# Optimization experiments

Hardware: AMD Instinct MI355X
Metric: run time of the kernel (lower is better)

## Reference

```python
"""One layer of a hybrid autoregressive decoder trunk.

Layer (sandwich RMSNorm around every sub-layer, macaron half-step FFNs):
  x = x + 1/2 * PostNorm(SwiGLU_1(PreNorm(x)))
  x = x +       PostNorm(Mixer(PreNorm(x)))
  x = x + 1/2 * PostNorm(SwiGLU_2(PreNorm(x)))
Mixer = parallel head groups (Hymba style) behind ONE combined input projection:
  columns [0:512)     -> multi-scale causal pooling mixer (PoolFormer style), 4 channel groups,
                         trailing windows 2/4/8/16 via cumulative sums, minus the token,
                         per-group linear map, per-channel scale
  columns [512:1280)  -> sliding-window (128) GQA with per-head attention sinks (gpt-oss style),
                         8 query heads / 2 kv heads, head_dim 64, partial rotary (first 16 dims,
                         theta 500000), computed in banded 128-query blocks
  each group output is RMS-normalised, concatenated (1024 wide) and mapped by ONE output projection.
Inputs: x (BATCH, SEQ, D_MODEL) float32, positions (BATCH, SEQ) int32, per-layer weights stacked on a
leading DEPTH axis. Output: (BATCH, SEQ, D_MODEL).
"""
import jax, jax.numpy as jnp
from jax import lax

D_MODEL = 1024
BATCH = 4
SEQ = 8192
DEPTH = 1

POOL_WINDOWS = (2, 4, 8, 16)
POOL_WIDTH = D_MODEL // 2
POOL_GROUP = POOL_WIDTH // len(POOL_WINDOWS)
HEAD_DIM = 64
N_HEADS = (D_MODEL // 2) // HEAD_DIM
N_KV_HEADS = 2
ATTN_WIDTH = N_HEADS * HEAD_DIM
KV_WIDTH = N_KV_HEADS * HEAD_DIM
WINDOW = 128
BLOCK = 128
ROPE_THETA = 500000.0
ROT_DIM = HEAD_DIM // 4
MIX_WIDTH = POOL_WIDTH + ATTN_WIDTH
IN_WIDTH = POOL_WIDTH + ATTN_WIDTH + 2 * KV_WIDTH
D_FF = 2816
EPS = 1e-6
NEG_INF = -1e30


def rms_norm(x, g):
    xf = x.astype(jnp.float32)
    y = xf * lax.rsqrt(jnp.mean(xf * xf, axis=-1, keepdims=True) + EPS)
    return (y * g.astype(jnp.float32)).astype(x.dtype)


def swiglu(h, w_gu, w_down):
    gate, up = jnp.split(h @ w_gu, 2, axis=-1)
    return (jax.nn.silu(gate) * up) @ w_down


def pool_mix(u, w_pool, pool_scale):
    B, S, C = u.shape
    uf = u.astype(jnp.float32)
    cs = jnp.concatenate([jnp.zeros((B, 1, C), jnp.float32), jnp.cumsum(uf, axis=1)], axis=1)
    t = jnp.arange(S)
    outs = []
    for g, w in enumerate(POOL_WINDOWS):
        lo, hi = g * POOL_GROUP, (g + 1) * POOL_GROUP
        start = jnp.maximum(t + 1 - w, 0)
        cnt = (t + 1 - start).astype(jnp.float32)
        csg = cs[:, :, lo:hi]
        mean = (csg[:, 1:] - csg[:, start]) / cnt[None, :, None]
        outs.append(mean - uf[:, :, lo:hi])
    d = jnp.stack(outs, axis=2).astype(u.dtype)
    y = jnp.einsum('bsgc,gcd->bsgd', d, w_pool).reshape(B, S, POOL_WIDTH)
    return y * pool_scale


def apply_partial_rope(x, cos, sin):
    half = ROT_DIM // 2
    x1, x2 = x[..., :half], x[..., half:ROT_DIM]
    rot = jnp.concatenate([x1 * cos - x2 * sin, x2 * cos + x1 * sin], axis=-1)
    return jnp.concatenate([rot, x[..., ROT_DIM:]], axis=-1)


def swa_with_sinks(q, k, v, sinks):
    B, S = q.shape[0], q.shape[1]
    nb = S // BLOCK
    G = N_HEADS // N_KV_HEADS
    qb = q.reshape(B, nb, BLOCK, N_KV_HEADS, G, HEAD_DIM)
    pad = ((0, 0), (BLOCK, 0), (0, 0), (0, 0))
    kp = jnp.pad(k, pad).reshape(B, nb + 1, BLOCK, N_KV_HEADS, HEAD_DIM)
    vp = jnp.pad(v, pad).reshape(B, nb + 1, BLOCK, N_KV_HEADS, HEAD_DIM)
    kb = jnp.concatenate([kp[:, :-1], kp[:, 1:]], axis=2)
    vb = jnp.concatenate([vp[:, :-1], vp[:, 1:]], axis=2)
    s = jnp.einsum('bnqkgd,bnjkd->bnkgqj', qb, kb,
                   preferred_element_type=jnp.float32) * (HEAD_DIM ** -0.5)
    qi = jnp.arange(BLOCK)[:, None]
    kj = jnp.arange(2 * BLOCK)[None, :]
    diff = qi + BLOCK - kj
    band = (diff >= 0) & (diff < WINDOW)
    key_abs = jnp.arange(nb)[:, None] * BLOCK - BLOCK + kj
    valid = band[None] & (key_abs >= 0)[:, None, :]
    s = jnp.where(valid[None, :, None, None], s, NEG_INF)
    sink = jnp.broadcast_to(sinks.astype(jnp.float32).reshape(1, 1, N_KV_HEADS, G, 1, 1),
                            s.shape[:-1] + (1,))
    p = jax.nn.softmax(jnp.concatenate([s, sink], axis=-1), axis=-1)[..., :-1]
    o = jnp.einsum('bnkgqj,bnjkd->bnqkgd', p.astype(v.dtype), vb)
    return o.reshape(B, S, ATTN_WIDTH)


def token_mixer(h, cos, sin, w_in, w_pool, pool_scale, sinks, g_pool, g_attn, w_out):
    B, S, _ = h.shape
    z = h @ w_in
    u = z[..., :POOL_WIDTH]
    q = z[..., POOL_WIDTH:MIX_WIDTH].reshape(B, S, N_HEADS, HEAD_DIM)
    k = z[..., MIX_WIDTH:MIX_WIDTH + KV_WIDTH].reshape(B, S, N_KV_HEADS, HEAD_DIM)
    v = z[..., MIX_WIDTH + KV_WIDTH:].reshape(B, S, N_KV_HEADS, HEAD_DIM)
    pool_out = pool_mix(u, w_pool, pool_scale)
    q = apply_partial_rope(q, cos, sin)
    k = apply_partial_rope(k, cos, sin)
    attn_out = swa_with_sinks(q, k, v, sinks)
    y = jnp.concatenate([rms_norm(pool_out, g_pool), rms_norm(attn_out, g_attn)], axis=-1)
    return y @ w_out


def setup_inputs(seed: int = 0) -> dict:
    key = jax.random.key(seed)
    ks = jax.random.split(key, 24)
    f32 = jnp.float32

    def w(k, shape, fan_in):
        return jax.random.normal(k, shape, f32) * fan_in ** -0.5

    def gain(k, n):
        return 1.0 + 0.05 * jax.random.normal(k, (DEPTH, n), f32)

    x = jax.random.normal(ks[0], (BATCH, SEQ, D_MODEL), f32)
    offset = jax.random.randint(ks[1], (BATCH, 1), 0, 4096, jnp.int32)
    positions = offset + jnp.arange(SEQ, dtype=jnp.int32)[None, :]
    return {
        "x": x,
        "positions": positions,
        "ffn1_pre": gain(ks[2], D_MODEL),
        "ffn1_w_gu": w(ks[3], (DEPTH, D_MODEL, 2 * D_FF), D_MODEL),
        "ffn1_w_down": w(ks[4], (DEPTH, D_FF, D_MODEL), D_FF),
        "ffn1_post": gain(ks[5], D_MODEL),
        "mix_pre": gain(ks[6], D_MODEL),
        "w_in": w(ks[7], (DEPTH, D_MODEL, IN_WIDTH), D_MODEL),
        "w_pool": w(ks[8], (DEPTH, len(POOL_WINDOWS), POOL_GROUP, POOL_GROUP), POOL_GROUP),
        "pool_scale": 0.5 + 0.05 * jax.random.normal(ks[9], (DEPTH, POOL_WIDTH), f32),
        "sinks": 0.5 * jax.random.normal(ks[10], (DEPTH, N_HEADS), f32),
        "g_pool": gain(ks[11], POOL_WIDTH),
        "g_attn": gain(ks[12], ATTN_WIDTH),
        "w_out": w(ks[13], (DEPTH, MIX_WIDTH, D_MODEL), MIX_WIDTH),
        "mix_post": gain(ks[14], D_MODEL),
        "ffn2_pre": gain(ks[15], D_MODEL),
        "ffn2_w_gu": w(ks[16], (DEPTH, D_MODEL, 2 * D_FF), D_MODEL),
        "ffn2_w_down": w(ks[17], (DEPTH, D_FF, D_MODEL), D_FF),
        "ffn2_post": gain(ks[18], D_MODEL),
    }


def reference(x, positions, ffn1_pre, ffn1_w_gu, ffn1_w_down, ffn1_post,
              mix_pre, w_in, w_pool, pool_scale, sinks, g_pool, g_attn, w_out, mix_post,
              ffn2_pre, ffn2_w_gu, ffn2_w_down, ffn2_post):
    inv_freq = ROPE_THETA ** (-jnp.arange(0, ROT_DIM, 2, dtype=jnp.float32) / ROT_DIM)
    ang = positions.astype(jnp.float32)[..., None] * inv_freq
    cos = jnp.cos(ang)[:, :, None, :].astype(x.dtype)
    sin = jnp.sin(ang)[:, :, None, :].astype(x.dtype)
    for l in range(DEPTH):
        h = swiglu(rms_norm(x, ffn1_pre[l]), ffn1_w_gu[l], ffn1_w_down[l])
        x = x + 0.5 * rms_norm(h, ffn1_post[l])
        h = token_mixer(rms_norm(x, mix_pre[l]), cos, sin, w_in[l], w_pool[l], pool_scale[l],
                        sinks[l], g_pool[l], g_attn[l], w_out[l])
        x = x + rms_norm(h, mix_post[l])
        h = swiglu(rms_norm(x, ffn2_pre[l]), ffn2_w_gu[l], ffn2_w_down[l])
        x = x + 0.5 * rms_norm(h, ffn2_post[l])
    return x
```

## Files before the change

kernel.hip:

```cpp
#include <hip/hip_runtime.h>
#include <hip/hip_cooperative_groups.h>
#include <cstdio>
#include <cstdint>
namespace cg = cooperative_groups;
namespace pg8 {
#define PG8_LAS __attribute__((address_space(3)))
typedef unsigned short bf16_t;
typedef short bf16x8 __attribute__((ext_vector_type(8)));
typedef float f32x4 __attribute__((ext_vector_type(4)));
typedef unsigned u32x4 __attribute__((ext_vector_type(4)));
constexpr int BM = 256, BK = 64, HALF = 128, HTB = HALF * BK * 2  , STAGE_BYTES = 8 * HTB, NXCD = 8, WGM = 8;

__host__ __device__ __forceinline__ int lds_byte(int r, int c) { const int st = (r >> 4) * 2 + (c >> 5), rr = r & 15, cc = c & 31, ob = rr * 64 + cc * 2; return st * 1024 + (ob ^ (((ob >> 9) & 1) << 5)); }
__host__ __device__ __forceinline__ void stage_rc(int b, int& R, int& C) { const int st = b / 1024, sb = b % 1024, swz = sb ^ (((sb >> 9) & 1) << 5); R = (st >> 1) * 16 + swz / 64; C = (st & 1) * 32 + (swz % 64) / 2; }
__host__ __device__ __forceinline__ int perm32(int rho) { const int n = rho >> 4, i = rho & 15; return 8 * (i >> 2) + 4 * n + (i & 3); }

struct Unit { int pm, pn; };
struct Gemm { const bf16_t* A; const bf16_t* Bt; int M, N, K; };

struct StaticOrder {
    int nM, nN, nwg, G, c;
    __host__ __device__ void init(int M, int N, int G_, int c_) { nM = M / BM; nN = N / BM; nwg = nM * nN; G = G_; c = c_; }
    __host__ __device__ bool next(int i, Unit& u) const {
        const long L = (long)i * G + c; if (L >= nwg) return false;
// ... 226 lines not shown
#undef PG8_BAR
#undef PG8_SCHED
}
}
constexpr int BATCH = 4, SEQ = 8192, D = 1024, M = BATCH * SEQ, FF = 2816, NGU = 2 * FF, NIN = 1280, NBLK = M / 128, NB_SEQ = SEQ / 128;
constexpr float EPS = 1e-6f;
constexpr float QSCALE = 0.125f * 1.4426950408889634f;
constexpr float LOG2E = 1.4426950408889634f;
constexpr int NWAVES = 8, NTHREADS = 512;
constexpr size_t MiB = 1u << 20;
constexpr size_t WS_WGU1 = 0, WS_WGU2 = 11 * MiB, WS_WD1 = 22 * MiB, WS_WD2 = 28 * MiB, WS_WIN = 34 * MiB, WS_WOUT = 37 * MiB, WS_WPOOL = 39 * MiB, WS_CS = 40 * MiB;
constexpr size_t WS_CTL = 46 * MiB, CTL_BYTES = 16384, WS_RA = 47 * MiB;
constexpr size_t WS_A = 48 * MiB, WS_HD = 112 * MiB, WS_H = 176 * MiB, WS_Z = 176 * MiB, WS_VT = 256 * MiB, WS_Y = 264 * MiB, WS_XR = 352 * MiB, WS_END = 416 * MiB;
static_assert((size_t)NGU * D * 2 <= 11 * MiB && (size_t)D * FF * 2 <= 6 * MiB && (size_t)NIN * D * 2 <= 3 * MiB && (size_t)M * 16 * 4 <= 8 * MiB, "ws map");
static_assert(WS_Z + (size_t)M * NIN * 2 <= WS_VT && WS_VT + (size_t)M * 128 * 2 <= WS_Y && WS_Y + (size_t)M * D * 2 <= WS_END && WS_H + (size_t)M * FF * 2 <= WS_XR && WS_XR + (size_t)M * D * 2 <= WS_END, "ws map 2");
constexpr int LDS_BYTES = 163840;
constexpr int KL_OFF = 0, KL_PITCH = 144, VL_OFF = 36864, VL_PITCH = 520, UL_OFF = 70144, UL_PITCH = 272, UL_ROWS = 143, DL_OFF = UL_OFF + 38912, DL_PITCH = 272;
constexpr int RAL_OFF = DL_OFF + 34816, ASTG_OFF = RAL_OFF + 512, MISC_OFF = ASTG_OFF + 16384;
static_assert(UL_ROWS * UL_PITCH <= 38912 && MISC_OFF >= 131072 && MISC_OFF + 128 <= LDS_BYTES && ASTG_OFF % 16 == 0 && DL_OFF % 16 == 0, "LDS map");

#define LAS __attribute__((address_space(3)))
typedef unsigned short bf16;
typedef unsigned u32x4 __attribute__((ext_vector_type(4)));
typedef unsigned u32x2 __attribute__((ext_vector_type(2)));
typedef float f32x4 __attribute__((ext_vector_type(4)));
typedef float f32x16 __attribute__((ext_vector_type(16)));
typedef short bf16x8 __attribute__((ext_vector_type(8)));
using pg8::cvtpk;
__device__ __forceinline__ float bflo(unsigned w) { return __uint_as_float(w << 16); }
__device__ __forceinline__ float bfhi(unsigned w) { return __uint_as_float(w & 0xffff0000u); }
__device__ __forceinline__ float wave_sum(float v) {
#pragma unroll
    for (int o = 1; o < 64; o <<= 1) v += __shfl_xor(v, o);
    return v;
}
__device__ __forceinline__ float half_sum32(float v) {
#pragma unroll
    for (int o = 1; o < 32; o <<= 1) v += __shfl_xor(v, o);
    return v;
}
__device__ __forceinline__ int crow(int r, int hi) { return (r & 3) + 8 * (r >> 2) + 4 * hi; }

struct Args {
    const float* x; const int* pos;
    const float *ffn1_pre, *ffn1_wgu, *ffn1_wd, *ffn1_post, *mix_pre, *w_in, *w_pool, *pool_scale, *sinks, *g_pool, *g_attn, *w_out, *mix_post, *ffn2_pre, *ffn2_wgu, *ffn2_wd, *ffn2_post;
    float* out; unsigned char* ws; int ph_lo, ph_hi;
};

__device__ __forceinline__ int dest_row(int mode, int n) {
    if (mode == 1) { return n < FF ? ((n >> 7) * 256 + (n & 127)) : ((((n - FF) >> 7) * 256) + 128 + ((n - FF) & 127)); }
    if (mode == 2) { if (n >= 512 && n < 1152) { const int d = n & 63; const int p = (d >= 4 && d < 8) ? d + 4 : ((d >= 8 && d < 12) ? d - 4 : d); return (n - d) + p; } return n; }
    return n;
}
__device__ __forceinline__ void transpose_item(const float* W, int K, int N, bf16* WT, int mode, LAS float* scr, int item, int lane, const float* gk = nullptr) {
    const int nblk = N / 32, kb = item / nblk, nb = item % nblk, k0 = 64 * kb, n0 = 32 * nb;
#pragma unroll 8
    for (int i = 0; i < 32; ++i) { const int kk = 2 * i + (lane >> 5); const float gg = gk ? gk[k0 + kk] : 1.0f; scr[kk * 33 + (lane & 31)] = W[(size_t)(k0 + kk) * N + n0 + (lane & 31)] * gg; }
    asm volatile("s_waitcnt lgkmcnt(0)" ::: "memory");
    const int c = lane & 7;
#pragma unroll
    for (int j = 0; j < 4; ++j) { const int n = (lane >> 3) + 8 * j; const LAS float* s = scr + (8 * c) * 33 + n;
        u32x4 o; o.x = cvtpk(s[0 * 33], s[1 * 33]); o.y = cvtpk(s[2 * 33], s[3 * 33]); o.z = cvtpk(s[4 * 33], s[5 * 33]); o.w = cvtpk(s[6 * 33], s[7 * 33]);
        *(u32x4*)(WT + (size_t)dest_row(mode, n0 + n) * K + k0 + 8 * c) = o; }
    asm volatile("s_waitcnt lgkmcnt(0)" ::: "memory");
}
__device__ __forceinline__ void sincos_f(float a, float& sn, float& cn) {
    const double ad = (double)a; const double q = __builtin_rint(ad * 0.63661977236758134308);
    const float r = (float)__builtin_fma(-q, 1.57079632679489661923, ad); const int qi = ((int)q) & 3;
    const float z = r * r;
    const float s = r + r * z * (-1.6666654611e-1f + z * (8.3321608736e-3f + z * (-1.9515295891e-4f)));
    const float c = 1.0f - 0.5f * z + z * z * (4.166664568298827e-2f + z * (-1.388731625493765e-3f + z * 2.443315711809948e-5f));
    sn = (qi == 0) ? s : (qi == 1) ? c : (qi == 2) ? -s : -c;
    cn = (qi == 0) ? c : (qi == 1) ? -s : (qi == 2) ? -c : s;
}
__device__ __forceinline__ float inv_freq(int i) {
    return i == 0 ? 1.0f : i == 1 ? 0.19392274474868576f : i == 2 ? 0.03760603093086393f : i == 3 ? 0.007292664737217109f : i == 4 ? 0.001414213562373095f : i == 5 ? 0.0002742481756762073f : i == 6 ? 5.318295896944988e-05f : 1.031338537721246e-05f;
}
__device__ __forceinline__ void prenorm_rows(const float* x, bf16* xb, float* rs, int gw, int NGW, int lane) {
    for (int m = gw; m < M; m += NGW) {
        const f32x4* xr = (const f32x4*)(x + (size_t)m * D) + lane; f32x4 v[4]; float s = 0.f;
#pragma unroll
        for (int j = 0; j < 4; ++j) { v[j] = xr[64 * j]; s += (v[j].x * v[j].x + v[j].y * v[j].y) + (v[j].z * v[j].z + v[j].w * v[j].w); }
        u32x2* o = (u32x2*)(xb + (size_t)m * D) + lane;
#pragma unroll
        for (int j = 0; j < 4; ++j) { u32x2 w; w.x = cvtpk(v[j].x, v[j].y); w.y = cvtpk(v[j].z, v[j].w); o[64 * j] = w; }
        const float r = 1.0f / sqrtf(wave_sum(s) * (1.0f / D) + EPS);
        if (lane == 0) rs[m] = r;
    }
}
template <bool HAS_A, bool XI_BF, bool XO_BF>
__device__ __forceinline__ void thin_rows(const void* xi, void* xo, const bf16* h, const float* gpost, float* rsout, float coef, int gw, int NGW, int lane) {
    for (int m = gw; m < M; m += NGW) {
        const u32x2* hr = (const u32x2*)(h + (size_t)m * D) + lane;
        f32x4 v[4], hv[4]; float s = 0.f;
#pragma unroll
        for (int j = 0; j < 4; ++j) {
            if (XI_BF) { const u32x2 w = ((const u32x2*)((const bf16*)xi + (size_t)m * D) + lane)[64 * j]; v[j] = (f32x4){bflo(w.x), bfhi(w.x), bflo(w.y), bfhi(w.y)}; }
            else v[j] = ((const f32x4*)((const float*)xi + (size_t)m * D) + lane)[64 * j];
            const u32x2 w = hr[64 * j]; hv[j] = (f32x4){bflo(w.x), bfhi(w.x), bflo(w.y), bfhi(w.y)};
            s += (hv[j].x * hv[j].x + hv[j].y * hv[j].y) + (hv[j].z * hv[j].z + hv[j].w * hv[j].w); }
        const float r1 = coef / sqrtf(wave_sum(s) * (1.0f / D) + EPS);
        float s2 = 0.f;
#pragma unroll
        for (int j = 0; j < 4; ++j) { const f32x4 gp = *((const f32x4*)gpost + lane + 64 * j); v[j] = v[j] + hv[j] * r1 * gp;
            s2 += (v[j].x * v[j].x + v[j].y * v[j].y) + (v[j].z * v[j].z + v[j].w * v[j].w); }
#pragma unroll
        for (int j = 0; j < 4; ++j) {
            if (XO_BF) { u32x2 w; w.x = cvtpk(v[j].x, v[j].y); w.y = cvtpk(v[j].z, v[j].w); ((u32x2*)((bf16*)xo + (size_t)m * D) + lane)[64 * j] = w; }
            else ((f32x4*)((float*)xo + (size_t)m * D) + lane)[64 * j] = v[j]; }
        if (HAS_A) { const float r2 = 1.0f / sqrtf(wave_sum(s2) * (1.0f / D) + EPS); if (lane == 0) rsout[m] = r2; }
// ... 24 lines not shown
    if (threadIdx.x == 0) (void)xb_add(&bar[XB_XCNT(b.x)], 1u);
    return b;
}
__device__ __forceinline__ void xcd_barrier_complete(unsigned* bar, unsigned x, unsigned& nloc, unsigned& nx) {
    const unsigned G = gridDim.x * gridDim.y * gridDim.z;
    unsigned sum, cnt, mine, sp = 0u;
    for (;;) {
        sum = 0u; cnt = 0u; mine = 0u;
#pragma unroll
        for (unsigned j = 0; j < 16; ++j) { const unsigned c = xb_ld(&bar[XB_XCNT(j)]); sum += c; cnt += (c > 0u) ? 1u : 0u; mine = (j == x) ? c : mine; }
        if (sum == G) break;
        __builtin_amdgcn_s_sleep(1);
        if ((++sp & 255u) == 0u) { if (xb_ld(&bar[XB_TMO])) break; if (sp > XB_SPIN_CAP) { atomicAdd(&bar[XB_TMO], 1u); break; } }
    }
    nloc = mine > 0u ? mine : 1u; nx = cnt > 0u ? cnt : 1u;
}

__device__ __forceinline__ void xcd_barrier(const XcdBarrier& b) {
    asm volatile("s_waitcnt vmcnt(0)" ::: "memory");
    __syncthreads();
    if (threadIdx.x == 0) {
        unsigned* bar = b.bar;
        __builtin_amdgcn_s_waitcnt(0);
        unsigned nloc = b.st[0], nx = b.st[1];
        if (nloc == 0u) { xcd_barrier_complete(bar, b.x, nloc, nx); b.st[0] = nloc; b.st[1] = nx; }
        const unsigned old = xb_add(&bar[XB_XSUB(b.x)], 1u);
        const unsigned gen = old / nloc;
        if (old + 1u == (gen + 1u) * nloc) {
            __builtin_amdgcn_fence(__ATOMIC_RELEASE, "agent");
            asm volatile("s_waitcnt vmcnt(0)" ::: "memory");
            const unsigned og = xb_add(&bar[XB_TOP], 1u);
            const unsigned tg = og / nx;
            if (og + 1u == (tg + 1u) * nx) xb_add(&bar[XB_TOPGEN], 1u);
            else XB_SPIN(xb_ld(&bar[XB_TOPGEN]) == tg, bar);
            __builtin_amdgcn_fence(__ATOMIC_ACQUIRE, "agent");
            xb_add(&bar[XB_XGEN(b.x)], 1u);
            asm volatile("s_waitcnt vmcnt(0)" ::: "memory");
        } else {
            XB_SPIN(xb_ld(&bar[XB_XGEN(b.x)]) == gen, bar);
            __builtin_amdgcn_fence(__ATOMIC_ACQUIRE, "agent");
            asm volatile("s_waitcnt vmcnt(0)" ::: "memory");
        }
    }
    __syncthreads();
}
#define MFMA32(a, b, c) __builtin_amdgcn_mfma_f32_32x32x16_bf16((a), (b), (c), 0, 0, 0)
__device__ __forceinline__ void load8(const bf16* p, float (&f)[8]) { const u32x4 w = *(const u32x4*)p;
    f[0] = bflo(w.x); f[1] = bfhi(w.x); f[2] = bflo(w.y); f[3] = bfhi(w.y); f[4] = bflo(w.z); f[5] = bfhi(w.z); f[6] = bflo(w.w); f[7] = bfhi(w.w); }

#define OPAQUE_V(x) asm volatile("" : "+v"(x))
#define OPAQUE_S(x) asm volatile("" : "+s"(x))
struct MixCtx { LAS unsigned char* lds; const bf16* Z; const bf16* Vt; const bf16* WpT; const float* pool_scale; const float* sinks; const float* g_pool; const float* g_attn; bf16* Y; float* RA; size_t rowbase; int b, n, htid, lane, hw; };

template <int G> __device__ __forceinline__ void pool_group(const MixCtx& c, f32x16& ssacc, unsigned (&kA)[16], unsigned (&kB)[16]) {
    constexpr int w = 2 << G;
    LAS unsigned char* lds = c.lds; int htid = c.htid, lane_ = c.lane, hw = c.hw; OPAQUE_V(htid); OPAQUE_V(lane_); OPAQUE_S(hw);
    const int r32 = lane_ & 31, hi = lane_ >> 5;
#pragma unroll
    for (int k = 0; k < 9; ++k) { const int i = htid + 256 * k, jr = i >> 4, cc = i & 15;
        if (jr < UL_ROWS) { u32x4 v = (u32x4){0u, 0u, 0u, 0u};
            if (c.n * 128 + jr - 15 >= 0) v = *(const u32x4*)(c.Z + (ptrdiff_t)((ptrdiff_t)c.rowbase + jr - 15) * NIN + G * 128 + cc * 8);
            *(LAS u32x4*)(lds + UL_OFF + jr * UL_PITCH + cc * 16) = v; } }
    __syncthreads();
    {
        const int c8 = htid & 15, t0 = (htid >> 4) * 8;
        const LAS unsigned char* ub = lds + UL_OFF + (15 + t0) * UL_PITCH + c8 * 16;
        float s[8], uv[8];
#pragma unroll
        for (int i = 0; i < 8; ++i) s[i] = 0.f;
#define LDU(row) do { const u32x4 w_ = *(const LAS u32x4*)(ub + (row) * UL_PITCH); uv[0] = bflo(w_.x); uv[1] = bfhi(w_.x); uv[2] = bflo(w_.y); uv[3] = bfhi(w_.y); uv[4] = bflo(w_.z); uv[5] = bfhi(w_.z); uv[6] = bflo(w_.w); uv[7] = bfhi(w_.w); } while (0)
#pragma unroll
        for (int j = 1 - w; j < 0; ++j) { LDU(j);
#pragma unroll
            for (int i = 0; i < 8; ++i) s[i] += uv[i]; }
#pragma unroll
        for (int tt = 0; tt < 8; ++tt) { const int t = t0 + tt;
            LDU(tt);
#pragma unroll
            for (int i = 0; i < 8; ++i) s[i] += uv[i];
            const int sp = c.n * 128 + t; const int cnt = (sp + 1 < w) ? sp + 1 : w; const float inv = 1.0f / (float)cnt;
            u32x4 o; o.x = cvtpk(s[0] * inv - uv[0], s[1] * inv - uv[1]); o.y = cvtpk(s[2] * inv - uv[2], s[3] * inv - uv[3]);
            o.z = cvtpk(s[4] * inv - uv[4], s[5] * inv - uv[5]); o.w = cvtpk(s[6] * inv - uv[6], s[7] * inv - uv[7]);
            *(LAS u32x4*)(lds + DL_OFF + t * DL_PITCH + c8 * 16) = o;
            LDU(tt - w + 1);
#pragma unroll
            for (int i = 0; i < 8; ++i) s[i] -= uv[i]; }
#undef LDU
    }
    __syncthreads();
#pragma unroll
    for (int j2 = 0; j2 < 2; ++j2) {
        f32x16 a0, a1;
#pragma unroll
        for (int i = 0; i < 16; ++i) { a0[i] = 0.f; a1[i] = 0.f; }
        const bf16* wp = c.WpT + (size_t)G * 16384 + (size_t)(64 * j2 + r32) * 128 + 8 * hi;
#pragma unroll
        for (int ks = 0; ks < 8; ++ks) {
            const bf16x8 A = *(const LAS bf16x8*)(lds + DL_OFF + (32 * hw + r32) * DL_PITCH + (16 * ks + 8 * hi) * 2);
            const bf16x8 B0 = *(const bf16x8*)(wp + 16 * ks), B1 = *(const bf16x8*)(wp + 32 * 128 + 16 * ks);
            a0 = MFMA32(A, B0, a0); a1 = MFMA32(A, B1, a1);
        }
        const float* psp = c.pool_scale + G * 128 + 64 * j2 + r32;
        const float ps0 = psp[0], ps1 = psp[32];
#pragma unroll
        for (int r = 0; r < 16; ++r) { const float v0 = a0[r] * ps0, v1 = a1[r] * ps1;
            { float q_ = ssacc[r] + (v0 * v0 + v1 * v1); asm volatile("" : "+v"(q_)); ssacc[r] = q_; }
            unsigned pk_ = cvtpk(v0, v1); asm volatile("" : "+v"(pk_));
            if (j2 == 0) kA[r] = pk_; else kB[r] = pk_; }
        __builtin_amdgcn_sched_barrier(0);
    }
    __syncthreads();
}
__device__ __forceinline__ void store_item(const MixCtx& c, LAS bf16* stg, const unsigned (&kp)[16], const float (&f)[16], const float* gptr, int colbase) {
    int lane = c.lane; OPAQUE_V(lane); const int r32 = lane & 31, hi = lane >> 5;
    const float g0 = gptr[r32], g1 = gptr[32 + r32];
#pragma unroll
    for (int r = 0; r < 16; ++r) { const int ro = (r & 3) + 8 * (r >> 2) + 4 * hi;
        stg[ro * 64 + r32] = (bf16)(cvtpk(bflo(kp[r]) * f[r] * g0, 0.f) & 0xffffu); stg[ro * 64 + 32 + r32] = (bf16)(cvtpk(bfhi(kp[r]) * f[r] * g1, 0.f) & 0xffffu); }
    asm volatile("s_waitcnt lgkmcnt(0)" ::: "memory");
    size_t yo = (c.rowbase + 32 * c.hw + (lane >> 3)) * D + colbase + (lane & 7) * 8; OPAQUE_V(yo); bf16* yb = c.Y + yo;
#pragma unroll
    for (int i = 0; i < 4; ++i) { const u32x4 v = *(const LAS u32x4*)(stg + (i * 8 + (lane >> 3)) * 64 + (lane & 7) * 8); *(u32x4*)(yb + (size_t)i * 8 * D) = v; }
    asm volatile("s_waitcnt lgkmcnt(0)" ::: "memory");
}
__device__ __forceinline__ void pool_half(const MixCtx& c) {
    f32x16 ssacc;
#pragma unroll
    for (int r = 0; r < 16; ++r) ssacc[r] = 0.f;
    unsigned a0[16], b0[16], a1[16], b1[16], a2[16], b2[16], a3[16], b3[16];
    pool_group<0>(c, ssacc, a0, b0); pool_group<1>(c, ssacc, a1, b1); pool_group<2>(c, ssacc, a2, b2); pool_group<3>(c, ssacc, a3, b3);
    int lane = c.lane; OPAQUE_V(lane); const int hi = lane >> 5;
    const LAS float* RAL = (const LAS float*)(c.lds + RAL_OFF);
    float f[16];
#pragma unroll
    for (int r = 0; r < 16; ++r) { const int ro = (r & 3) + 8 * (r >> 2) + 4 * hi; const float ss = half_sum32(ssacc[r]);
        f[r] = __builtin_amdgcn_rsqf(ss * (1.0f / 512.0f) + EPS) * __builtin_amdgcn_rcpf(RAL[32 * c.hw + ro]); }
    if (c.htid < 128) c.RA[c.rowbase + c.htid] = RAL[c.htid];
    LAS bf16* stg = (LAS bf16*)(c.lds + UL_OFF) + c.hw * 2048;
    store_item(c, stg, a0, f, c.g_pool, 0); store_item(c, stg, b0, f, c.g_pool + 64, 64);
    store_item(c, stg, a1, f, c.g_pool + 128, 128); store_item(c, stg, b1, f, c.g_pool + 192, 192);
    store_item(c, stg, a2, f, c.g_pool + 256, 256); store_item(c, stg, b2, f, c.g_pool + 320, 320);
    store_item(c, stg, a3, f, c.g_pool + 384, 384); store_item(c, stg, b3, f, c.g_pool + 448, 448);
    __syncthreads();
}
template <int KH, int GI> __device__ __forceinline__ void att_item(const MixCtx& c, bf16x8 (&qr)[4], const bf16* qp, f32x16& ssacc) {
    LAS unsigned char* lds = c.lds; int lane_ = c.lane, rg = c.hw; OPAQUE_V(lane_); OPAQUE_S(rg);
    const int r32 = lane_ & 31, hi = lane_ >> 5, n = c.n;
    constexpr int h = KH * 4 + GI;
    f32x16 S[5];
#pragma unroll
    for (int t = 0; t < 5; ++t) {
#pragma unroll
        for (int i = 0; i < 16; ++i) S[t][i] = 0.f;
#pragma unroll
        for (int d0 = 0; d0 < 4; ++d0) { const bf16x8 kf = *(const LAS bf16x8*)(lds + KL_OFF + (32 * (rg + t) + r32) * KL_PITCH + (16 * d0 + 8 * hi) * 2);
            S[t] = MFMA32(kf, qr[d0], S[t]); }
        if (t & 1) __builtin_amdgcn_sched_barrier(0);
    }
    if (GI < 3) {
#pragma unroll
        for (int d0 = 0; d0 < 4; ++d0) qr[d0] = *(const bf16x8*)(qp + 64 * (GI + 1) + 16 * d0);
    }
    const float sinkl = c.sinks[h] * LOG2E;
    const float g0 = c.g_attn[h * 64 + r32], g1 = c.g_attn[h * 64 + 32 + r32];
    float mx = sinkl;
#pragma unroll
    for (int t = 0; t < 5; ++t)
#pragma unroll
        for (int r = 0; r < 16; ++r) {
            const bool tv = (n > 0) || (rg + t >= 4);
            const bool valid = (t == 0) ? (tv && (crow(r, hi) > r32)) : (t == 4) ? (crow(r, hi) <= r32) : tv;
            const float sv = valid ? S[t][r] : -1e30f; S[t][r] = sv; mx = fmaxf(mx, sv); }
    mx = fmaxf(mx, __shfl_xor(mx, 32));
    float sum = 0.f;
#pragma unroll
    for (int t = 0; t < 5; ++t)
#pragma unroll
        for (int r = 0; r < 16; ++r) { const float p = __builtin_amdgcn_exp2f(S[t][r] - mx); S[t][r] = p; sum += p; }
    sum += __shfl_xor(sum, 32);
    sum += __builtin_amdgcn_exp2f(sinkl - mx);
    const float linv = 1.0f / sum;
    f32x16 o0, o1;
#pragma unroll
    for (int i = 0; i < 16; ++i) { o0[i] = 0.f; o1[i] = 0.f; }
#pragma unroll
    for (int t = 0; t < 5; ++t)
#pragma unroll
        for (int s = 0; s < 2; ++s) {
            u32x4 pw; pw.x = cvtpk(S[t][8 * s + 0], S[t][8 * s + 1]); pw.y = cvtpk(S[t][8 * s + 2], S[t][8 * s + 3]); pw.z = cvtpk(S[t][8 * s + 4], S[t][8 * s + 5]); pw.w = cvtpk(S[t][8 * s + 6], S[t][8 * s + 7]);
            const bf16x8 pa = __builtin_bit_cast(bf16x8, pw);
            const int keyb = 32 * (rg + t) + 16 * s + 4 * hi;
            const LAS unsigned char* vb = lds + VL_OFF + r32 * VL_PITCH + keyb * 2;
            const u32x2 l0 = *(const LAS u32x2*)(vb), h0 = *(const LAS u32x2*)(vb + 16);
            const u32x2 l1 = *(const LAS u32x2*)(vb + 32 * VL_PITCH), h1 = *(const LAS u32x2*)(vb + 32 * VL_PITCH + 16);
            const bf16x8 v0 = __builtin_bit_cast(bf16x8, ((u32x4){l0.x, l0.y, h0.x, h0.y})), v1 = __builtin_bit_cast(bf16x8, ((u32x4){l1.x, l1.y, h1.x, h1.y}));
            o0 = MFMA32(pa, v0, o0); o1 = MFMA32(pa, v1, o1);
            if (s == 1) __builtin_amdgcn_sched_barrier(0);
        }
    LAS bf16* stg = (LAS bf16*)(lds + ASTG_OFF) + rg * 2048;
#pragma unroll
    for (int r = 0; r < 16; ++r) { const int ro = (r & 3) + 8 * (r >> 2) + 4 * hi; const float li = __shfl(linv, ro);
        const float v0 = o0[r] * li, v1 = o1[r] * li;
        { float q_ = ssacc[r] + (v0 * v0 + v1 * v1); asm volatile("" : "+v"(q_)); ssacc[r] = q_; }
        stg[ro * 64 + r32] = (bf16)(cvtpk(v0 * g0, 0.f) & 0xffffu); stg[ro * 64 + 32 + r32] = (bf16)(cvtpk(v1 * g1, 0.f) & 0xffffu); }
    asm volatile("s_waitcnt lgkmcnt(0)" ::: "memory");
    size_t yo = (c.rowbase + 32 * rg + (lane_ >> 3)) * D + 512 + h * 64 + (lane_ & 7) * 8; OPAQUE_V(yo); bf16* yb = c.Y + yo;
#pragma unroll
    for (int i = 0; i < 4; ++i) { const u32x4 v = *(const LAS u32x4*)(stg + (i * 8 + (lane_ >> 3)) * 64 + (lane_ & 7) * 8); *(u32x4*)(yb + (size_t)i * 8 * D) = v; }
    asm volatile("s_waitcnt lgkmcnt(0)" ::: "memory");
}
template <int KH> __device__ __forceinline__ void att_kvhead(const MixCtx& c, f32x16& ssacc) {
    LAS unsigned char* lds = c.lds; int htid = c.htid; OPAQUE_V(htid); const int n = c.n;
    const bf16* qp = c.Z + (c.rowbase + 32 * c.hw + (c.lane & 31)) * NIN + 512 + (KH * 4) * 64 + 8 * (c.lane >> 5);
    bf16x8 qr[4];
#pragma unroll
    for (int d0 = 0; d0 < 4; ++d0) qr[d0] = *(const bf16x8*)(qp + 16 * d0);
#pragma unroll
    for (int k = 0; k < 8; ++k) {
        const int i = htid + 256 * k, key = i >> 3, cc = i & 7; const bool valid = (n > 0) || (key >= 128);
        u32x4 v = (u32x4){0u, 0u, 0u, 0u};
        if (valid) v = *(const u32x4*)(c.Z + (c.rowbase + key - 128) * NIN + 1024 + KH * 64 + cc * 8);
        *(LAS u32x4*)(lds + KL_OFF + key * KL_PITCH + cc * 16) = v;
    }
#pragma unroll
    for (int k = 0; k < 8; ++k) {
        const int i = htid + 256 * k, d = i >> 5, cc = i & 31; const bool valid = (n > 0) || (cc >= 16);
        u32x4 v = (u32x4){0u, 0u, 0u, 0u};
        if (valid) v = *(const u32x4*)(c.Vt + ((size_t)((c.b * 2 + KH) * 64 + d)) * SEQ + n * 128 - 128 + cc * 8);
        LAS u32x2* dst = (LAS u32x2*)(lds + VL_OFF + d * VL_PITCH + cc * 16);
        dst[0] = (u32x2){v.x, v.y}; dst[1] = (u32x2){v.z, v.w};
    }
    __syncthreads();
    att_item<KH, 0>(c, qr, qp, ssacc); __syncthreads();
    att_item<KH, 1>(c, qr, qp, ssacc); __syncthreads();
    att_item<KH, 2>(c, qr, qp, ssacc); __syncthreads();
    att_item<KH, 3>(c, qr, qp, ssacc);
}
__device__ __forceinline__ void att_half(const MixCtx& c) {
    f32x16 ssacc;
#pragma unroll
    for (int r = 0; r < 16; ++r) ssacc[r] = 0.f;
    att_kvhead<0>(c, ssacc); __syncthreads();
    att_kvhead<1>(c, ssacc);
    { int lane = c.lane; OPAQUE_V(lane); const int r32 = lane & 31, hi = lane >> 5; LAS float* RAL = (LAS float*)(c.lds + RAL_OFF);
#pragma unroll
      for (int r = 0; r < 16; ++r) { const int ro = (r & 3) + 8 * (r >> 2) + 4 * hi; const float ss = half_sum32(ssacc[r]);
          if (r32 == 0) RAL[32 * c.hw + ro] = __builtin_amdgcn_rsqf(ss * (1.0f / 512.0f) + EPS); } }
    __syncthreads(); __syncthreads(); __syncthreads(); __syncthreads();
}
__device__ __forceinline__ void mixer_block(LAS unsigned char* lds, int blk, const bf16* Z, const bf16* Vt, const bf16* WpT, const float* pool_scale, const float* sinks,
                                            const float* g_pool, const float* g_attn, bf16* Y, float* RA, int tid, int wid, int lane) {
    OPAQUE_V(tid); OPAQUE_V(lane); OPAQUE_S(wid);
    MixCtx c; c.lds = lds; c.Z = Z; c.Vt = Vt; c.WpT = WpT; c.pool_scale = pool_scale; c.sinks = sinks; c.g_pool = g_pool; c.g_attn = g_attn; c.Y = Y; c.RA = RA; c.rowbase = (size_t)blk * 128;
    c.b = blk / NB_SEQ; c.n = blk % NB_SEQ; c.htid = tid & 255; c.lane = lane; c.hw = wid & 3;
    if (wid < 4) pool_half(c); else att_half(c);
}
__global__ void __launch_bounds__(NTHREADS, 2) hybrid_fwd(Args args) {
    extern __shared__ __attribute__((aligned(16))) unsigned char lds_raw[];
    LAS unsigned char* lds = (LAS unsigned char*)lds_raw;
    cg::grid_group grid = cg::this_grid();
    const int tid = threadIdx.x, lane = tid & 63, wid = __builtin_amdgcn_readfirstlane(tid >> 6);
    const int G = gridDim.x, bx = blockIdx.x;
    const int vcu = (G % 8 == 0) ? (bx % 8) * (G / 8) + bx / 8 : bx;
    const int gw = vcu * NWAVES + wid, NGW = G * NWAVES;
    unsigned char* ws = args.ws;
    bf16 *Wgu1 = (bf16*)(ws + WS_WGU1), *Wgu2 = (bf16*)(ws + WS_WGU2), *Wd1 = (bf16*)(ws + WS_WD1), *Wd2 = (bf16*)(ws + WS_WD2), *Win = (bf16*)(ws + WS_WIN), *Wout = (bf16*)(ws + WS_WOUT), *WpT = (bf16*)(ws + WS_WPOOL);
    float* CS = (float*)(ws + WS_CS);
    bf16 *HD = (bf16*)(ws + WS_HD), *H = (bf16*)(ws + WS_H), *Z = (bf16*)(ws + WS_Z), *Vt = (bf16*)(ws + WS_VT), *Y = (bf16*)(ws + WS_Y), *XR = (bf16*)(ws + WS_XR); float* RAg = (float*)(ws + WS_RA); float* RS = (float*)(ws + WS_RA + 512 * 1024);
    const int lo = args.ph_lo, hi = args.ph_hi;
#define IN(k) (lo <= (k) && (k) < hi)
#define SEAM(k) do { if (IN(k) && IN((k) + 1)) { if ((k) == 0) grid.sync(); else xcd_barrier(bar); } } while (0)
    if (tid < 32) ((LAS unsigned*)(lds + MISC_OFF))[tid] = 0u;
    __syncthreads();
    XcdBarrier bar; bar.bar = (unsigned*)(ws + WS_CTL); bar.x = 0; bar.st = nullptr;
    if (hi - lo > 1) bar = xcd_barrier_post((unsigned*)(ws + WS_CTL), (volatile LAS unsigned*)(lds + MISC_OFF) + 8);

    if (IN(0)) {
        LAS float* scr = (LAS float*)(lds + wid * 16384);
        constexpr int I_GU = (D / 64) * (NGU / 32), I_DN = (FF / 64) * (D / 32), I_IN = (D / 64) * (NIN / 32), I_OUT = (D / 64) * (D / 32), I_PL = 4 * 2 * 4;
        constexpr int NITEMS = 2 * I_GU + 2 * I_DN + I_IN + I_OUT + I_PL;
        for (int it = gw; it < NITEMS; it += NGW) {
            int r = it;
            if (r < I_GU) { transpose_item(args.ffn1_wgu, D, NGU, Wgu1, 1, scr, r, lane, args.ffn1_pre); continue; } r -= I_GU;
            if (r < I_GU) { transpose_item(args.ffn2_wgu, D, NGU, Wgu2, 1, scr, r, lane, args.ffn2_pre); continue; } r -= I_GU;
            if (r < I_DN) { transpose_item(args.ffn1_wd, FF, D, Wd1, 0, scr, r, lane); continue; } r -= I_DN;
            if (r < I_DN) { transpose_item(args.ffn2_wd, FF, D, Wd2, 0, scr, r, lane); continue; } r -= I_DN;
            if (r < I_IN) { transpose_item(args.w_in, D, NIN, Win, 2, scr, r, lane, args.mix_pre); continue; } r -= I_IN;
            if (r < I_OUT) { transpose_item(args.w_out, D, D, Wout, 0, scr, r, lane); continue; } r -= I_OUT;
            { const int g = r >> 3; transpose_item(args.w_pool + (size_t)g * 16384, 128, 128, WpT + (size_t)g * 16384, 0, scr, r & 7, lane); }
        }
        for (int idx = vcu * NTHREADS + tid; idx < M * 8; idx += G * NTHREADS) {
            const int row = idx >> 3, i = idx & 7; const float ang = (float)args.pos[row] * inv_freq(i);
            float sn, cn; sincos_f(ang, sn, cn); CS[(size_t)row * 16 + i] = cn; CS[(size_t)row * 16 + 8 + i] = sn;
        }
        prenorm_rows(args.x, XR, RS, gw, NGW, lane);
    }
    SEAM(0);
    if (IN(1)) {
        pg8::Gemm g{XR, Wgu1, M, NGU, D}; pg8::StaticOrder S; S.init(M, NGU, G, bx); pg8::EpiSwiGLU E{H, FF, RS};
        pg8::gemm_phase<pg8::EpiSwiGLU, pg8::StaticOrder, true, true>(lds, g, S, E);
    }
    SEAM(1);
    if (IN(2)) {
        pg8::Gemm g{H, Wd1, M, D, FF}; pg8::StaticOrder S; S.init(M, D, G, bx); pg8::EpiBf16<0> E{HD, D, nullptr, 0, 0, 1.f};
        pg8::gemm_phase<pg8::EpiBf16<0>, pg8::StaticOrder, true, true>(lds, g, S, E);
    }
    SEAM(2);
    if (IN(3)) thin_rows<true, false, true>(args.x, XR, HD, args.ffn1_post, RS, 0.5f, gw, NGW, lane);
    SEAM(3);
    if (IN(4)) {
        pg8::Gemm g{XR, Win, M, NIN, D}; pg8::StaticOrder S; S.init(M, NIN, G, bx); pg8::EpiZ E{Z, Vt, CS, QSCALE, SEQ, RS};
        pg8::gemm_phase<pg8::EpiZ, pg8::StaticOrder, true, true>(lds, g, S, E);
    }
    SEAM(4);
    if (IN(5)) { for (int blk = vcu; blk < NBLK; blk += G) mixer_block(lds, blk, Z, Vt, WpT, args.pool_scale, args.sinks, args.g_pool, args.g_attn, Y, RAg, tid, wid, lane); }
    SEAM(5);
    if (IN(6)) {
        pg8::Gemm g{Y, Wout, M, D, D}; pg8::StaticOrder S; S.init(M, D, G, bx); pg8::EpiRowScale E{HD, D, RAg};
        pg8::gemm_phase<pg8::EpiRowScale, pg8::StaticOrder, true, true>(lds, g, S, E);
    }
    SEAM(6);
    if (IN(7)) thin_rows<true, true, true>(XR, XR, HD, args.mix_post, RS, 1.0f, gw, NGW, lane);
    SEAM(7);
    if (IN(8)) {
        pg8::Gemm g{XR, Wgu2, M, NGU, D}; pg8::StaticOrder S; S.init(M, NGU, G, bx); pg8::EpiSwiGLU E{H, FF, RS};
        pg8::gemm_phase<pg8::EpiSwiGLU, pg8::StaticOrder, true, true>(lds, g, S, E);
    }
    SEAM(8);
    if (IN(9)) {
        pg8::Gemm g{H, Wd2, M, D, FF}; pg8::StaticOrder S; S.init(M, D, G, bx); pg8::EpiBf16<0> E{HD, D, nullptr, 0, 0, 1.f};
        pg8::gemm_phase<pg8::EpiBf16<0>, pg8::StaticOrder, true, true>(lds, g, S, E);
    }
    SEAM(9);
    if (IN(10)) thin_rows<false, true, false>(XR, args.out, HD, args.ffn2_post, nullptr, 0.5f, gw, NGW, lane);
#undef IN
#undef SEAM
}

#ifndef MK_N_LAUNCHES
#define MK_N_LAUNCHES 1
#endif
extern "C" void kernel_launch(void* const* d_in, const int* in_sizes, int n_in, void* d_out, int out_size, void* d_ws, size_t ws_size, hipStream_t stream) {
// ... 31 lines not shown
```

Before: 1.391 ms.

## Offload pooling input loads to attention waves and fold gains into weights

The attention half-workgroup now prefetches each pooling group's input tile from global memory into registers and writes it to LDS between its own attention items. The pooling waves then only run the window-sum and matmul stages, so the global-load latency overlaps with attention work. The per-channel pool_scale is folded into the transposed pool weights, and the g_pool and g_attn gains are folded into the rows of the output projection during weight preparation. This removes per-element multiplies and gain loads in the mixer. The two half-workgroups must still hit matching barrier counts, which adds coupling and risk to the schedule.

```diff
diff --git a/kernel.hip b/kernel.hip
--- a/kernel.hip
+++ b/kernel.hip
@@ -302,10 +302,10 @@
     if (mode == 2) { if (n >= 512 && n < 1152) { const int d = n & 63; const int p = (d >= 4 && d < 8) ? d + 4 : ((d >= 8 && d < 12) ? d - 4 : d); return (n - d) + p; } return n; }
     return n;
 }
-__device__ __forceinline__ void transpose_item(const float* W, int K, int N, bf16* WT, int mode, LAS float* scr, int item, int lane, const float* gk = nullptr) {
+__device__ __forceinline__ void transpose_item(const float* W, int K, int N, bf16* WT, int mode, LAS float* scr, int item, int lane, const float* gk = nullptr, const float* gk2 = nullptr, const float* gn = nullptr) {
     const int nblk = N / 32, kb = item / nblk, nb = item % nblk, k0 = 64 * kb, n0 = 32 * nb;
 #pragma unroll 8
-    for (int i = 0; i < 32; ++i) { const int kk = 2 * i + (lane >> 5); const float gg = gk ? gk[k0 + kk] : 1.0f; scr[kk * 33 + (lane & 31)] = W[(size_t)(k0 + kk) * N + n0 + (lane & 31)] * gg; }
+    for (int i = 0; i < 32; ++i) { const int kk = 2 * i + (lane >> 5); const int kr = k0 + kk; float gg = gk ? ((gk2 && kr >= 512) ? gk2[kr - 512] : gk[kr]) : 1.0f; if (gn) gg *= gn[n0 + (lane & 31)]; scr[kk * 33 + (lane & 31)] = W[(size_t)kr * N + n0 + (lane & 31)] * gg; }
     asm volatile("s_waitcnt lgkmcnt(0)" ::: "memory");
     const int c = lane & 7;
 #pragma unroll
@@ -436,42 +436,47 @@
 #define OPAQUE_S(x) asm volatile("" : "+s"(x))
 struct MixCtx { LAS unsigned char* lds; const bf16* Z; const bf16* Vt; const bf16* WpT; const float* pool_scale; const float* sinks; const float* g_pool; const float* g_attn; bf16* Y; float* RA; size_t rowbase; int b, n, htid, lane, hw; };
 
-template <int G> __device__ __forceinline__ void pool_group(const MixCtx& c, f32x16& ssacc, unsigned (&kA)[16], unsigned (&kB)[16]) {
+__device__ __forceinline__ void u_load(const MixCtx& c, int g, u32x4 (&pre)[9]) {
+    int htid = c.htid; OPAQUE_V(htid);
+#pragma unroll
+    for (int k = 0; k < 9; ++k) { const int i = htid + 256 * k, jr = i >> 4, cc = i & 15; pre[k] = (u32x4){0u, 0u, 0u, 0u};
+        if (jr < UL_ROWS && c.n * 128 + jr - 15 >= 0) pre[k] = *(const u32x4*)(c.Z + (ptrdiff_t)((ptrdiff_t)c.rowbase + jr - 15) * NIN + g * 128 + cc * 8); }
+}
+__device__ __forceinline__ void u_store(const MixCtx& c, const u32x4 (&pre)[9]) {
+    int htid = c.htid; OPAQUE_V(htid);
+#pragma unroll
+    for (int k = 0; k < 9; ++k) { const int i = htid + 256 * k, jr = i >> 4, cc = i & 15; if (jr < UL_ROWS) *(LAS u32x4*)(c.lds + UL_OFF + jr * UL_PITCH + cc * 16) = pre[k]; }
+}
+template <int G> __device__ __forceinline__ void pool_D(const MixCtx& c) {
     constexpr int w = 2 << G;
-    LAS unsigned char* lds = c.lds; int htid = c.htid, lane_ = c.lane, hw = c.hw; OPAQUE_V(htid); OPAQUE_V(lane_); OPAQUE_S(hw);
+    LAS unsigned char* lds = c.lds; int htid = c.htid; OPAQUE_V(htid);
+    const int c8 = htid & 15, t0 = (htid >> 4) * 8;
+    const LAS unsigned char* ub = lds + UL_OFF + (15 + t0) * UL_PITCH + c8 * 16;
+    float s[8], uv[8];
+#pragma unroll
+    for (int i = 0; i < 8; ++i) s[i] = 0.f;
+#define LDU(row) do { const u32x4 w_ = *(const LAS u32x4*)(ub + (row) * UL_PITCH); uv[0] = bflo(w_.x); uv[1] = bfhi(w_.x); uv[2] = bflo(w_.y); uv[3] = bfhi(w_.y); uv[4] = bflo(w_.z); uv[5] = bfhi(w_.z); uv[6] = bflo(w_.w); uv[7] = bfhi(w_.w); } while (0)
+#pragma unroll
+    for (int j = 1 - w; j < 0; ++j) { LDU(j);
+#pragma unroll
+        for (int i = 0; i < 8; ++i) s[i] += uv[i]; }
+#pragma unroll
+    for (int tt = 0; tt < 8; ++tt) { const int t = t0 + tt;
+        LDU(tt);
+#pragma unroll
+        for (int i = 0; i < 8; ++i) s[i] += uv[i];
+        const int sp = c.n * 128 + t; const int cnt = (sp + 1 < w) ? sp + 1 : w; const float inv = 1.0f / (float)cnt;
+        u32x4 o; o.x = cvtpk(s[0] * inv - uv[0], s[1] * inv - uv[1]); o.y = cvtpk(s[2] * inv - uv[2], s[3] * inv - uv[3]);
+        o.z = cvtpk(s[4] * inv - uv[4], s[5] * inv - uv[5]); o.w = cvtpk(s[6] * inv - uv[6], s[7] * inv - uv[7]);
+        *(LAS u32x4*)(lds + DL_OFF + t * DL_PITCH + c8 * 16) = o;
+        LDU(tt - w + 1);
+#pragma unroll
+        for (int i = 0; i < 8; ++i) s[i] -= uv[i]; }
+#undef LDU
+}
+template <int G> __device__ __forceinline__ void pool_M(const MixCtx& c, f32x16& ssacc, unsigned (&kA)[16], unsigned (&kB)[16]) {
+    LAS unsigned char* lds = c.lds; int lane_ = c.lane, hw = c.hw; OPAQUE_V(lane_); OPAQUE_S(hw);
     const int r32 = lane_ & 31, hi = lane_ >> 5;
-#pragma unroll
-    for (int k = 0; k < 9; ++k) { const int i = htid + 256 * k, jr = i >> 4, cc = i & 15;
-        if (jr < UL_ROWS) { u32x4 v = (u32x4){0u, 0u, 0u, 0u};
-            if (c.n * 128 + jr - 15 >= 0) v = *(const u32x4*)(c.Z + (ptrdiff_t)((ptrdiff_t)c.rowbase + jr - 15) * NIN + G * 128 + cc * 8);
-            *(LAS u32x4*)(lds + UL_OFF + jr * UL_PITCH + cc * 16) = v; } }
-    __syncthreads();
-    {
-        const int c8 = htid & 15, t0 = (htid >> 4) * 8;
-        const LAS unsigned char* ub = lds + UL_OFF + (15 + t0) * UL_PITCH + c8 * 16;
-        float s[8], uv[8];
-#pragma unroll
-        for (int i = 0; i < 8; ++i) s[i] = 0.f;
-#define LDU(row) do { const u32x4 w_ = *(const LAS u32x4*)(ub + (row) * UL_PITCH); uv[0] = bflo(w_.x); uv[1] = bfhi(w_.x); uv[2] = bflo(w_.y); uv[3] = bfhi(w_.y); uv[4] = bflo(w_.z); uv[5] = bfhi(w_.z); uv[6] = bflo(w_.w); uv[7] = bfhi(w_.w); } while (0)
-#pragma unroll
-        for (int j = 1 - w; j < 0; ++j) { LDU(j);
-#pragma unroll
-            for (int i = 0; i < 8; ++i) s[i] += uv[i]; }
-#pragma unroll
-        for (int tt = 0; tt < 8; ++tt) { const int t = t0 + tt;
-            LDU(tt);
-#pragma unroll
-            for (int i = 0; i < 8; ++i) s[i] += uv[i];
-            const int sp = c.n * 128 + t; const int cnt = (sp + 1 < w) ? sp + 1 : w; const float inv = 1.0f / (float)cnt;
-            u32x4 o; o.x = cvtpk(s[0] * inv - uv[0], s[1] * inv - uv[1]); o.y = cvtpk(s[2] * inv - uv[2], s[3] * inv - uv[3]);
-            o.z = cvtpk(s[4] * inv - uv[4], s[5] * inv - uv[5]); o.w = cvtpk(s[6] * inv - uv[6], s[7] * inv - uv[7]);
-            *(LAS u32x4*)(lds + DL_OFF + t * DL_PITCH + c8 * 16) = o;
-            LDU(tt - w + 1);
-#pragma unroll
-            for (int i = 0; i < 8; ++i) s[i] -= uv[i]; }
-#undef LDU
-    }
-    __syncthreads();
 #pragma unroll
     for (int j2 = 0; j2 < 2; ++j2) {
         f32x16 a0, a1;
@@ -484,23 +489,19 @@
             const bf16x8 B0 = *(const bf16x8*)(wp + 16 * ks), B1 = *(const bf16x8*)(wp + 32 * 128 + 16 * ks);
             a0 = MFMA32(A, B0, a0); a1 = MFMA32(A, B1, a1);
         }
-        const float* psp = c.pool_scale + G * 128 + 64 * j2 + r32;
-        const float ps0 = psp[0], ps1 = psp[32];
-#pragma unroll
-        for (int r = 0; r < 16; ++r) { const float v0 = a0[r] * ps0, v1 = a1[r] * ps1;
+#pragma unroll
+        for (int r = 0; r < 16; ++r) { const float v0 = a0[r], v1 = a1[r];
             { float q_ = ssacc[r] + (v0 * v0 + v1 * v1); asm volatile("" : "+v"(q_)); ssacc[r] = q_; }
             unsigned pk_ = cvtpk(v0, v1); asm volatile("" : "+v"(pk_));
             if (j2 == 0) kA[r] = pk_; else kB[r] = pk_; }
         __builtin_amdgcn_sched_barrier(0);
     }
-    __syncthreads();
-}
-__device__ __forceinline__ void store_item(const MixCtx& c, LAS bf16* stg, const unsigned (&kp)[16], const float (&f)[16], const float* gptr, int colbase) {
+}
+__device__ __forceinline__ void store_item(const MixCtx& c, LAS bf16* stg, const unsigned (&kp)[16], const float (&f)[16], int colbase) {
     int lane = c.lane; OPAQUE_V(lane); const int r32 = lane & 31, hi = lane >> 5;
-    const float g0 = gptr[r32], g1 = gptr[32 + r32];
 #pragma unroll
     for (int r = 0; r < 16; ++r) { const int ro = (r & 3) + 8 * (r >> 2) + 4 * hi;
-        stg[ro * 64 + r32] = (bf16)(cvtpk(bflo(kp[r]) * f[r] * g0, 0.f) & 0xffffu); stg[ro * 64 + 32 + r32] = (bf16)(cvtpk(bfhi(kp[r]) * f[r] * g1, 0.f) & 0xffffu); }
+        stg[ro * 64 + r32] = (bf16)(cvtpk(bflo(kp[r]) * f[r], 0.f) & 0xffffu); stg[ro * 64 + 32 + r32] = (bf16)(cvtpk(bfhi(kp[r]) * f[r], 0.f) & 0xffffu); }
     asm volatile("s_waitcnt lgkmcnt(0)" ::: "memory");
     size_t yo = (c.rowbase + 32 * c.hw + (lane >> 3)) * D + colbase + (lane & 7) * 8; OPAQUE_V(yo); bf16* yb = c.Y + yo;
 #pragma unroll
@@ -512,7 +513,12 @@
 #pragma unroll
     for (int r = 0; r < 16; ++r) ssacc[r] = 0.f;
     unsigned a0[16], b0[16], a1[16], b1[16], a2[16], b2[16], a3[16], b3[16];
-    pool_group<0>(c, ssacc, a0, b0); pool_group<1>(c, ssacc, a1, b1); pool_group<2>(c, ssacc, a2, b2); pool_group<3>(c, ssacc, a3, b3);
+    __syncthreads();
+    pool_D<0>(c); __syncthreads(); pool_M<0>(c, ssacc, a0, b0); __syncthreads();
+    pool_D<1>(c); __syncthreads(); pool_M<1>(c, ssacc, a1, b1); __syncthreads();
+    pool_D<2>(c); __syncthreads(); pool_M<2>(c, ssacc, a2, b2); __syncthreads();
+    pool_D<3>(c); __syncthreads(); pool_M<3>(c, ssacc, a3, b3); __syncthreads();
+    __syncthreads();
     int lane = c.lane; OPAQUE_V(lane); const int hi = lane >> 5;
     const LAS float* RAL = (const LAS float*)(c.lds + RAL_OFF);
     float f[16];
@@ -521,10 +527,8 @@
         f[r] = __builtin_amdgcn_rsqf(ss * (1.0f / 512.0f) + EPS) * __builtin_amdgcn_rcpf(RAL[32 * c.hw + ro]); }
     if (c.htid < 128) c.RA[c.rowbase + c.htid] = RAL[c.htid];
     LAS bf16* stg = (LAS bf16*)(c.lds + UL_OFF) + c.hw * 2048;
-    store_item(c, stg, a0, f, c.g_pool, 0); store_item(c, stg, b0, f, c.g_pool + 64, 64);
-    store_item(c, stg, a1, f, c.g_pool + 128, 128); store_item(c, stg, b1, f, c.g_pool + 192, 192);
-    store_item(c, stg, a2, f, c.g_pool + 256, 256); store_item(c, stg, b2, f, c.g_pool + 320, 320);
-    store_item(c, stg, a3, f, c.g_pool + 384, 384); store_item(c, stg, b3, f, c.g_pool + 448, 448);
+    store_item(c, stg, a0, f, 0); store_item(c, stg, b0, f, 64); store_item(c, stg, a1, f, 128); store_item(c, stg, b1, f, 192);
+    store_item(c, stg, a2, f, 256); store_item(c, stg, b2, f, 320); store_item(c, stg, a3, f, 384); store_item(c, stg, b3, f, 448);
     __syncthreads();
 }
 template <int KH, int GI> __device__ __forceinline__ void att_item(const MixCtx& c, bf16x8 (&qr)[4], const bf16* qp, f32x16& ssacc) {
@@ -546,7 +550,6 @@
         for (int d0 = 0; d0 < 4; ++d0) qr[d0] = *(const bf16x8*)(qp + 64 * (GI + 1) + 16 * d0);
     }
     const float sinkl = c.sinks[h] * LOG2E;
-    const float g0 = c.g_attn[h * 64 + r32], g1 = c.g_attn[h * 64 + 32 + r32];
     float mx = sinkl;
 #pragma unroll
     for (int t = 0; t < 5; ++t)
@@ -586,17 +589,15 @@
     for (int r = 0; r < 16; ++r) { const int ro = (r & 3) + 8 * (r >> 2) + 4 * hi; const float li = __shfl(linv, ro);
         const float v0 = o0[r] * li, v1 = o1[r] * li;
         { float q_ = ssacc[r] + (v0 * v0 + v1 * v1); asm volatile("" : "+v"(q_)); ssacc[r] = q_; }
-        stg[ro * 64 + r32] = (bf16)(cvtpk(v0 * g0, 0.f) & 0xffffu); stg[ro * 64 + 32 + r32] = (bf16)(cvtpk(v1 * g1, 0.f) & 0xffffu); }
+        stg[ro * 64 + r32] = (bf16)(cvtpk(v0, 0.f) & 0xffffu); stg[ro * 64 + 32 + r32] = (bf16)(cvtpk(v1, 0.f) & 0xffffu); }
     asm volatile("s_waitcnt lgkmcnt(0)" ::: "memory");
     size_t yo = (c.rowbase + 32 * rg + (lane_ >> 3)) * D + 512 + h * 64 + (lane_ & 7) * 8; OPAQUE_V(yo); bf16* yb = c.Y + yo;
 #pragma unroll
     for (int i = 0; i < 4; ++i) { const u32x4 v = *(const LAS u32x4*)(stg + (i * 8 + (lane_ >> 3)) * 64 + (lane_ & 7) * 8); *(u32x4*)(yb + (size_t)i * 8 * D) = v; }
     asm volatile("s_waitcnt lgkmcnt(0)" ::: "memory");
 }
-template <int KH> __device__ __forceinline__ void att_kvhead(const MixCtx& c, f32x16& ssacc) {
+template <int KH> __device__ __forceinline__ void att_fill(const MixCtx& c, bf16x8 (&qr)[4], const bf16* qp) {
     LAS unsigned char* lds = c.lds; int htid = c.htid; OPAQUE_V(htid); const int n = c.n;
-    const bf16* qp = c.Z + (c.rowbase + 32 * c.hw + (c.lane & 31)) * NIN + 512 + (KH * 4) * 64 + 8 * (c.lane >> 5);
-    bf16x8 qr[4];
 #pragma unroll
     for (int d0 = 0; d0 < 4; ++d0) qr[d0] = *(const bf16x8*)(qp + 16 * d0);
 #pragma unroll
@@ -614,23 +615,30 @@
         LAS u32x2* dst = (LAS u32x2*)(lds + VL_OFF + d * VL_PITCH + cc * 16);
         dst[0] = (u32x2){v.x, v.y}; dst[1] = (u32x2){v.z, v.w};
     }
-    __syncthreads();
-    att_item<KH, 0>(c, qr, qp, ssacc); __syncthreads();
-    att_item<KH, 1>(c, qr, qp, ssacc); __syncthreads();
-    att_item<KH, 2>(c, qr, qp, ssacc); __syncthreads();
-    att_item<KH, 3>(c, qr, qp, ssacc);
 }
 __device__ __forceinline__ void att_half(const MixCtx& c) {
     f32x16 ssacc;
 #pragma unroll
     for (int r = 0; r < 16; ++r) ssacc[r] = 0.f;
-    att_kvhead<0>(c, ssacc); __syncthreads();
-    att_kvhead<1>(c, ssacc);
+    const bf16* qp0 = c.Z + (c.rowbase + 32 * c.hw + (c.lane & 31)) * NIN + 512 + 8 * (c.lane >> 5);
+    const bf16* qp1 = qp0 + 256;
+    bf16x8 qr[4]; u32x4 pre[9];
+    u_load(c, 0, pre); att_fill<0>(c, qr, qp0); u_store(c, pre);            __syncthreads();
+    u_load(c, 1, pre); att_item<0, 0>(c, qr, qp0, ssacc);                  __syncthreads();
+    u_store(c, pre);   att_item<0, 1>(c, qr, qp0, ssacc);                  __syncthreads();
+    u_load(c, 2, pre); att_item<0, 2>(c, qr, qp0, ssacc);                  __syncthreads();
+    u_store(c, pre);   att_item<0, 3>(c, qr, qp0, ssacc);                  __syncthreads();
+    u_load(c, 3, pre); att_fill<1>(c, qr, qp1);                            __syncthreads();
+    u_store(c, pre);   att_item<1, 0>(c, qr, qp1, ssacc);                  __syncthreads();
+    att_item<1, 1>(c, qr, qp1, ssacc);                                     __syncthreads();
+    att_item<1, 2>(c, qr, qp1, ssacc);                                     __syncthreads();
+    att_item<1, 3>(c, qr, qp1, ssacc);
     { int lane = c.lane; OPAQUE_V(lane); const int r32 = lane & 31, hi = lane >> 5; LAS float* RAL = (LAS float*)(c.lds + RAL_OFF);
 #pragma unroll
       for (int r = 0; r < 16; ++r) { const int ro = (r & 3) + 8 * (r >> 2) + 4 * hi; const float ss = half_sum32(ssacc[r]);
           if (r32 == 0) RAL[32 * c.hw + ro] = __builtin_amdgcn_rsqf(ss * (1.0f / 512.0f) + EPS); } }
-    __syncthreads(); __syncthreads(); __syncthreads(); __syncthreads();
+    __syncthreads();
+    __syncthreads();
 }
 __device__ __forceinline__ void mixer_block(LAS unsigned char* lds, int blk, const bf16* Z, const bf16* Vt, const bf16* WpT, const float* pool_scale, const float* sinks,
                                             const float* g_pool, const float* g_attn, bf16* Y, float* RA, int tid, int wid, int lane) {
@@ -670,8 +678,8 @@
             if (r < I_DN) { transpose_item(args.ffn1_wd, FF, D, Wd1, 0, scr, r, lane); continue; } r -= I_DN;
             if (r < I_DN) { transpose_item(args.ffn2_wd, FF, D, Wd2, 0, scr, r, lane); continue; } r -= I_DN;
             if (r < I_IN) { transpose_item(args.w_in, D, NIN, Win, 2, scr, r, lane, args.mix_pre); continue; } r -= I_IN;
-            if (r < I_OUT) { transpose_item(args.w_out, D, D, Wout, 0, scr, r, lane); continue; } r -= I_OUT;
-            { const int g = r >> 3; transpose_item(args.w_pool + (size_t)g * 16384, 128, 128, WpT + (size_t)g * 16384, 0, scr, r & 7, lane); }
+            if (r < I_OUT) { transpose_item(args.w_out, D, D, Wout, 0, scr, r, lane, args.g_pool, args.g_attn); continue; } r -= I_OUT;
+            { const int g = r >> 3; transpose_item(args.w_pool + (size_t)g * 16384, 128, 128, WpT + (size_t)g * 16384, 0, scr, r & 7, lane, nullptr, nullptr, args.pool_scale + g * 128); }
         }
         for (int idx = vcu * NTHREADS + tid; idx < M * 8; idx += G * NTHREADS) {
             const int row = idx >> 3, i = idx & 7; const float ang = (float)args.pos[row] * inv_freq(i);
```

Result: no change. 1.373 ms (-1.3%).
